# Optimization experiments

Hardware: AMD Instinct MI355X
Metric: run time of the kernel (lower is better)

## Reference

```python
"""Hybrid decoder trunk: DEPTH layers of parallel head groups (sliding-window GQA with attention sinks + HGRN2 gated linear recurrence) sharing one input and one output projection, followed by a SwiGLU FFN, with sandwich RMSNorm and gated per-layer input embeddings.

Inputs:  x (BATCH, SEQ, D_MODEL) f32, p (DEPTH, BATCH, SEQ, 256) f32, positions (BATCH, SEQ) int32, per-layer parameters stacked on a leading DEPTH axis.
Output:  (BATCH, SEQ, D_MODEL) residual stream after DEPTH layers.
"""
import jax, jax.numpy as jnp
from jax import lax
import numpy as np

D_MODEL = 2048
BATCH = 4
SEQ = 4096
DEPTH = 2

D_MIX = D_MODEL
ATTN_WIDTH = D_MIX // 2
HGRN_WIDTH = D_MIX - ATTN_WIDTH
HEAD_DIM = 64
N_Q_HEADS = ATTN_WIDTH // HEAD_DIM
N_KV_HEADS = 4
Q_PER_KV = N_Q_HEADS // N_KV_HEADS
WINDOW = 128
ATTN_BLOCK = WINDOW
ROPE_THETA = 10000.0
MASK_VALUE = -1e30
HGRN_EXPAND = 128
HGRN_HEADS = HGRN_WIDTH // HGRN_EXPAND
HGRN_VDIM = HGRN_WIDTH // HGRN_HEADS
HGRN_CHUNK = 64
D_FF = ((8 * D_MODEL // 3 + 255) // 256) * 256
D_PLE = 256
RMS_EPS = 1e-6
KV_WIDTH = N_KV_HEADS * HEAD_DIM
IN_SIZES = (ATTN_WIDTH, KV_WIDTH, KV_WIDTH, HGRN_WIDTH, HGRN_WIDTH, HGRN_WIDTH, HGRN_WIDTH)
SPLIT_POINTS = tuple(int(v) for v in np.cumsum(IN_SIZES)[:-1])
D_IN = sum(IN_SIZES)


def rms_norm(x, gain):
    xf = x.astype(jnp.float32)
    y = xf * lax.rsqrt(jnp.mean(xf * xf, axis=-1, keepdims=True) + RMS_EPS)
    return (y * gain.astype(jnp.float32)).astype(x.dtype)


def rope(x, positions):
    half = HEAD_DIM // 2
    inv_freq = ROPE_THETA ** (-jnp.arange(half, dtype=jnp.float32) / half)
    ang = positions.astype(jnp.float32)[..., None] * inv_freq
    cos = jnp.cos(ang)[:, :, None, :]
    sin = jnp.sin(ang)[:, :, None, :]
    xf = x.astype(jnp.float32)
    x1, x2 = xf[..., :half], xf[..., half:]
    out = jnp.concatenate([x1 * cos - x2 * sin, x2 * cos + x1 * sin], axis=-1)
    return out.astype(x.dtype)


def sliding_window_attention(q, k, v, sinks):
    B, S = q.shape[0], q.shape[1]
    nb = S // ATTN_BLOCK
    L = ATTN_BLOCK
    qb = q.reshape(B, nb, L, N_KV_HEADS, Q_PER_KV, HEAD_DIM)
    kb = k.reshape(B, nb, L, N_KV_HEADS, HEAD_DIM)
    vb = v.reshape(B, nb, L, N_KV_HEADS, HEAD_DIM)
    prev = lambda t: jnp.concatenate([jnp.zeros_like(t[:, :1]), t[:, :-1]], axis=1)
    kk = jnp.concatenate([prev(kb), kb], axis=2)
    vv = jnp.concatenate([prev(vb), vb], axis=2)
    scores = jnp.einsum('bnqhgd,bnkhd->bnhgqk', qb, kk,
                        preferred_element_type=jnp.float32) * (HEAD_DIM ** -0.5)
    qi = jnp.arange(L)[:, None] + L
    ki = jnp.arange(2 * L)[None, :]
    rel = qi - ki
    band = (rel >= 0) & (rel < WINDOW)
    valid = band[None] & ((jnp.arange(nb)[:, None, None] > 0) | (ki >= L)[None])
    scores = jnp.where(valid[None, :, None, None], scores, MASK_VALUE)
    sink = sinks.astype(jnp.float32).reshape(N_KV_HEADS, Q_PER_KV)[None, None, :, :, None, None]
    m = jnp.maximum(jnp.max(scores, axis=-1, keepdims=True), sink)
    e = jnp.exp(scores - m)
    probs = e / (jnp.sum(e, axis=-1, keepdims=True) + jnp.exp(sink - m))
    out = jnp.einsum('bnhgqk,bnkhd->bnqhgd', probs.astype(vv.dtype), vv)
    return out.reshape(B, S, N_Q_HEADS * HEAD_DIM)


def hgrn2_chunkwise(q, k, v, log_f):
    B, S = q.shape[0], q.shape[1]
    nc = S // HGRN_CHUNK
    C = HGRN_CHUNK

    def to_chunks(t):
        return t.astype(jnp.float32).reshape(B, nc, C, HGRN_HEADS, t.shape[-1]).transpose(1, 0, 3, 2, 4)

    qc, kc, vc, gc = to_chunks(q), to_chunks(k), to_chunks(v), to_chunks(log_f)
    causal = jnp.tril(jnp.ones((C, C), dtype=bool))

    def step(state, inp):
        q_, k_, v_, g_ = inp
        b = jnp.cumsum(g_, axis=2)
        diff = b[:, :, :, None, :] - b[:, :, None, :, :]
        decay = jnp.exp(jnp.where(causal[None, None, :, :, None], diff, MASK_VALUE))
        a = jnp.einsum('bhtk,bhsk,bhtsk->bhts', q_, k_, decay)
        o = jnp.einsum('bhts,bhsv->bhtv', a, v_) + \
            jnp.einsum('bhtk,bhkv->bhtv', q_ * jnp.exp(b), state)
        b_last = b[:, :, -1:, :]
        new_state = state * jnp.exp(b_last)[:, :, 0, :, None] + \
            jnp.einsum('bhsk,bhsv->bhkv', k_ * jnp.exp(b_last - b), v_)
        return new_state, o

    s0 = jnp.zeros((B, HGRN_HEADS, HGRN_EXPAND, HGRN_VDIM), jnp.float32)
    _, o = lax.scan(step, s0, (qc, kc, vc, gc))
    return o.transpose(1, 0, 3, 2, 4).reshape(B, S, HGRN_HEADS, HGRN_VDIM)


def hybrid_mixer(h, positions, w_in, sinks, lb, attn_gain, hgrn_gain, w_out):
    B, S = h.shape[0], h.shape[1]
    proj = h @ w_in
    q, k, v, hq, hf, hi, hg = jnp.split(proj, SPLIT_POINTS, axis=-1)
    q = rope(q.reshape(B, S, N_Q_HEADS, HEAD_DIM), positions)
    k = rope(k.reshape(B, S, N_KV_HEADS, HEAD_DIM), positions)
    v = v.reshape(B, S, N_KV_HEADS, HEAD_DIM)
    attn = rms_norm(sliding_window_attention(q, k, v, sinks), attn_gain)
    z = hf.astype(jnp.float32)
    lbf = lb.astype(jnp.float32)
    f = lbf + (1.0 - lbf) * jax.nn.sigmoid(z)
    log_f = jnp.log(f)
    k_in = (1.0 - lbf) * jax.nn.sigmoid(-z)
    hq_ = jax.nn.silu(hq.astype(jnp.float32))
    shp = (B, S, HGRN_HEADS, HGRN_EXPAND)
    o = hgrn2_chunkwise(hq_.reshape(shp), k_in.reshape(shp),
                        hi.reshape(B, S, HGRN_HEADS, HGRN_VDIM), log_f.reshape(shp))
    o = rms_norm(o, hgrn_gain.reshape(HGRN_HEADS, HGRN_VDIM)).reshape(B, S, HGRN_WIDTH)
    hgrn = (o * jax.nn.silu(hg.astype(jnp.float32))).astype(h.dtype)
    return jnp.concatenate([attn, hgrn], axis=-1) @ w_out


def setup_inputs(seed: int = 0) -> dict:
    key = jax.random.key(seed)
    ks = jax.random.split(key, 24)
    f32 = jnp.float32
    nrm = lambda k, shape, scale: jax.random.normal(k, shape, f32) * scale
    gain = lambda k, shape: 1.0 + 0.05 * jax.random.normal(k, shape, f32)
    offsets = jax.random.randint(ks[2], (BATCH, 1), 0, 1024, dtype=jnp.int32)
    positions = offsets + jnp.arange(SEQ, dtype=jnp.int32)[None, :]
    return {
        "x": nrm(ks[0], (BATCH, SEQ, D_MODEL), 1.0),
        "p": nrm(ks[1], (DEPTH, BATCH, SEQ, D_PLE), 1.0),
        "positions": positions,
        "w_in": nrm(ks[3], (DEPTH, D_MODEL, D_IN), D_MODEL ** -0.5),
        "attn_sinks": nrm(ks[4], (DEPTH, N_Q_HEADS), 1.0),
        "hgrn_lb_logits": nrm(ks[5], (DEPTH, HGRN_WIDTH), 0.5),
        "attn_out_gain": gain(ks[6], (DEPTH, ATTN_WIDTH)),
        "hgrn_out_gain": gain(ks[7], (DEPTH, HGRN_WIDTH)),
        "w_out": nrm(ks[8], (DEPTH, D_MIX, D_MODEL), D_MIX ** -0.5),
        "pre_mix_gain": gain(ks[9], (DEPTH, D_MODEL)),
        "post_mix_gain": gain(ks[10], (DEPTH, D_MODEL)),
        "pre_ffn_gain": gain(ks[11], (DEPTH, D_MODEL)),
        "post_ffn_gain": gain(ks[12], (DEPTH, D_MODEL)),
        "w_ffn_gate": nrm(ks[13], (DEPTH, D_MODEL, D_FF), D_MODEL ** -0.5),
        "w_ffn_up": nrm(ks[14], (DEPTH, D_MODEL, D_FF), D_MODEL ** -0.5),
        "w_ffn_down": nrm(ks[15], (DEPTH, D_FF, D_MODEL), D_FF ** -0.5),
        "ple_gain": gain(ks[16], (DEPTH, D_MODEL)),
        "w_ple_gate": nrm(ks[17], (DEPTH, D_MODEL, D_MODEL), D_MODEL ** -0.5),
        "w_ple_proj": nrm(ks[18], (DEPTH, D_PLE, D_MODEL), 0.5 * D_PLE ** -0.5),
    }


def reference(x, p, positions, w_in, attn_sinks, hgrn_lb_logits, attn_out_gain, hgrn_out_gain,
              w_out, pre_mix_gain, post_mix_gain, pre_ffn_gain, post_ffn_gain,
              w_ffn_gate, w_ffn_up, w_ffn_down, ple_gain, w_ple_gate, w_ple_proj):
    lb_soft = jax.nn.softmax(hgrn_lb_logits.astype(jnp.float32), axis=0)
    lower_bounds = jnp.cumsum(lb_soft, axis=0) - lb_soft[0:1]
    for i in range(DEPTH):
        h = rms_norm(x, pre_mix_gain[i])
        m = hybrid_mixer(h, positions, w_in[i], attn_sinks[i], lower_bounds[i],
                         attn_out_gain[i], hgrn_out_gain[i], w_out[i])
        x = x + rms_norm(m, post_mix_gain[i])
        h = rms_norm(x, pre_ffn_gain[i])
        f = (jax.nn.silu(h @ w_ffn_gate[i]) * (h @ w_ffn_up[i])) @ w_ffn_down[i]
        x = x + rms_norm(f, post_ffn_gain[i])
        gate = jax.nn.sigmoid(rms_norm(x, ple_gain[i]) @ w_ple_gate[i])
        x = x + (p[i] @ w_ple_proj[i]) * gate
    return x
```

## Files before the change

### kernel.hip

```cpp
#include <hip/hip_runtime.h>
#include <hip/hip_cooperative_groups.h>
#include <cstdio>
#include <cstdint>
namespace cg = cooperative_groups;

#ifndef PH
#define PH 63
#endif
#ifndef NAIVE_MIX
#define NAIVE_MIX 0
#endif

namespace pg8 {
#define PG8_LAS __attribute__((address_space(3)))
typedef unsigned short bf16_t;
typedef short bf16x8 __attribute__((ext_vector_type(8)));
typedef float f32x4 __attribute__((ext_vector_type(4)));
typedef unsigned u32x4 __attribute__((ext_vector_type(4)));
constexpr int BM = 256, BK = 64, HALF = 128, HTB = HALF * BK * 2, STAGE_BYTES = 8 * HTB, NXCD = 8, WGM = 8;

__host__ __device__ __forceinline__ int lds_byte(int r, int c) { const int st = (r >> 4) * 2 + (c >> 5), rr = r & 15, cc = c & 31, ob = rr * 64 + cc * 2; return st * 1024 + (ob ^ (((ob >> 9) & 1) << 5)); }
__host__ __device__ __forceinline__ void stage_rc(int b, int& R, int& C) { const int st = b / 1024, sb = b % 1024, swz = sb ^ (((sb >> 9) & 1) << 5); R = (st >> 1) * 16 + swz / 64; C = (st & 1) * 32 + (swz % 64) / 2; }
__host__ __device__ __forceinline__ int perm32(int rho) { const int n = rho >> 4, i = rho & 15; return 8 * (i >> 2) + 4 * n + (i & 3); }

// ... 559 lines not shown
        l += shx(l, lane, 32);
        l += __builtin_amdgcn_exp2f(sink2 - mx);
        f32x16 O[2]; O[0] = (f32x16){}; O[1] = (f32x16){};
#pragma unroll
        for (int jt = 0; jt < 5; ++jt)
#pragma unroll
            for (int sp = 0; sp < 2; ++sp) {
                const bf16x8 pf = pack8(S[jt][8 * sp], S[jt][8 * sp + 1], S[jt][8 * sp + 2], S[jt][8 * sp + 3], S[jt][8 * sp + 4], S[jt][8 * sp + 5], S[jt][8 * sp + 6], S[jt][8 * sp + 7]);
                const int kk = t0 + 32 * jt + 16 * sp + 4 * h;
#pragma unroll
                for (int dt = 0; dt < 2; ++dt) {
                    const LAS unsigned char* vrow = Vt + (32 * dt + r) * AT_VSTR + kk * 2;
                    const u32x2 lo = *(const LAS u32x2*)vrow, hi2 = *(const LAS u32x2*)(vrow + 16);
                    u32x4 w; w.x = lo.x; w.y = lo.y; w.z = hi2.x; w.w = hi2.y;
                    O[dt] = __builtin_amdgcn_mfma_f32_32x32x16_bf16(__builtin_bit_cast(bf16x8, w), pf, O[dt], 0, 0, 0);
                }
            }
        const float il = 1.0f / l; float ss = 0.f;
#pragma unroll
        for (int dt = 0; dt < 2; ++dt)
#pragma unroll
            for (int gp = 0; gp < 4; ++gp) {
                const float o0 = O[dt][4 * gp] * il, o1 = O[dt][4 * gp + 1] * il, o2 = O[dt][4 * gp + 2] * il, o3 = O[dt][4 * gp + 3] * il;
                ss += (o0 * o0 + o1 * o1) + (o2 * o2 + o3 * o3);
                u32x2 w; w.x = cvt_pk_bf16(o0, o1); w.y = cvt_pk_bf16(o2, o3);
                *(u32x2*)(qp + 32 * dt + 8 * gp + 4 * h) = w;
            }
        ss += shx(ss, lane, 32);
        if (h == 0) fx_add(ssqA + qrow, ss);
    }
    __syncthreads();
}

constexpr int HG_STR = 144;
__device__ __forceinline__ void hgrn_h1_unit(LAS unsigned char* lds, const bf16_t* KIN, const float* G, const bf16_t* HI, bf16_t* SB, float* DEC, int unit, int tid, int lane, int wave) {
    const int c = unit & 63, bh = unit >> 6, b = bh >> 3, h = bh & 7;
    const size_t row0 = (size_t)b * SEQ + c * 64;
    LAS unsigned char* Kt = lds;
    LAS unsigned char* Vt = lds + 128 * HG_STR;
    LAS float* tot = (LAS float*)(lds + 2 * 128 * HG_STR);
    const int k = tid & 127, sg = tid >> 7;
    float bl[16]; float run = 0.f;
#pragma unroll
    for (int i = 0; i < 16; ++i) { run += G[(row0 + sg * 16 + i) * 1024 + h * 128 + k]; bl[i] = run; }
    tot[sg * 128 + k] = run;
    float kv[16], vv[16];
#pragma unroll
    for (int i = 0; i < 16; ++i) { kv[i] = bf2f(KIN[(row0 + sg * 16 + i) * 1024 + h * 128 + k]); vv[i] = bf2f(HI[(row0 + sg * 16 + i) * 1024 + h * 128 + k]); }
    __syncthreads();
    const float t0 = tot[k], t1 = tot[128 + k], t2 = tot[256 + k], t3 = tot[384 + k];
    const float blast = (t0 + t1) + (t2 + t3);
    const float off = (sg > 0 ? t0 : 0.f) + (sg > 1 ? t1 : 0.f) + (sg > 2 ? t2 : 0.f);
    if (sg == 0) DEC[(size_t)unit * 128 + k] = __expf(blast);
    float kt[16];
#pragma unroll
    for (int i = 0; i < 16; ++i) kt[i] = kv[i] * __expf(blast - (bl[i] + off));
    {
        u32x4 w0, w1;
        w0.x = pk2(kt[0], kt[1]); w0.y = pk2(kt[2], kt[3]); w0.z = pk2(kt[4], kt[5]); w0.w = pk2(kt[6], kt[7]);
        w1.x = pk2(kt[8], kt[9]); w1.y = pk2(kt[10], kt[11]); w1.z = pk2(kt[12], kt[13]); w1.w = pk2(kt[14], kt[15]);
        *(LAS u32x4*)(Kt + k * HG_STR + sg * 32) = w0; *(LAS u32x4*)(Kt + k * HG_STR + sg * 32 + 16) = w1;
        w0.x = pk2(vv[0], vv[1]); w0.y = pk2(vv[2], vv[3]); w0.z = pk2(vv[4], vv[5]); w0.w = pk2(vv[6], vv[7]);
        w1.x = pk2(vv[8], vv[9]); w1.y = pk2(vv[10], vv[11]); w1.z = pk2(vv[12], vv[13]); w1.w = pk2(vv[14], vv[15]);
        *(LAS u32x4*)(Vt + k * HG_STR + sg * 32) = w0; *(LAS u32x4*)(Vt + k * HG_STR + sg * 32 + 16) = w1;
    }
    __syncthreads();
    const int vt = wave >> 1, kt0 = (wave & 1) * 2, r = lane & 31, hh = lane >> 5;
    f32x16 acc0 = {}, acc1 = {};
#pragma unroll
    for (int st = 0; st < 4; ++st) {
        const bf16x8 af = *(const LAS bf16x8*)(Vt + (32 * vt + r) * HG_STR + (16 * st + 8 * hh) * 2);
        const bf16x8 b0 = *(const LAS bf16x8*)(Kt + (32 * kt0 + r) * HG_STR + (16 * st + 8 * hh) * 2);
        const bf16x8 b1 = *(const LAS bf16x8*)(Kt + (32 * (kt0 + 1) + r) * HG_STR + (16 * st + 8 * hh) * 2);
        acc0 = __builtin_amdgcn_mfma_f32_32x32x16_bf16(af, b0, acc0, 0, 0, 0);
        acc1 = __builtin_amdgcn_mfma_f32_32x32x16_bf16(af, b1, acc1, 0, 0, 0);
    }
    bf16_t* sb = SB + (size_t)unit * 16384;
#pragma unroll
    for (int rg = 0; rg < 16; ++rg) {
        const int v = 32 * vt + crow(rg, hh);
        sb[v * 128 + 32 * kt0 + r] = (bf16_t)f2bf(acc0[rg]);
        sb[v * 128 + 32 * (kt0 + 1) + r] = (bf16_t)f2bf(acc1[rg]);
    }
    __syncthreads();
}

__device__ __forceinline__ void hgrn_scan(bf16_t* SB, const float* DEC, int gtid, int nthr) {
    for (int item = gtid; item < 32 * 128 * 32; item += nthr) {
        const int kq = item & 31, v = (item >> 5) & 127, bh = item >> 12;
        f32x4 st = (f32x4){0.f, 0.f, 0.f, 0.f};
        u32x2* p = (u32x2*)(SB + ((size_t)bh * 64 * 128 + v) * 128 + kq * 4);
        const f32x4* dp = (const f32x4*)(DEC + (size_t)bh * 64 * 128 + kq * 4);
#pragma unroll 8
        for (int c = 0; c < 64; ++c) {
            const u32x2 d = p[(size_t)c * 16384 / 4]; const f32x4 dc = dp[c * 32];
            u32x2 o; o.x = cvt_pk_bf16(st[0], st[1]); o.y = cvt_pk_bf16(st[2], st[3]);
            p[(size_t)c * 16384 / 4] = o;
            st[0] = dc[0] * st[0] + bflo(d.x); st[1] = dc[1] * st[1] + bfhi(d.x); st[2] = dc[2] * st[2] + bflo(d.y); st[3] = dc[3] * st[3] + bfhi(d.y);
        }
    }
}

constexpr int H3_BSTR = 528, H3_QSTR = 272, H3_B_OFF = 0, H3_Q_OFF = 64 * H3_BSTR, H3_K_OFF = H3_Q_OFF + 64 * H3_QSTR, H3_V_OFF = H3_K_OFF + 64 * H3_QSTR, H3_T_OFF = H3_V_OFF + 128 * HG_STR, H3_O_OFF = H3_T_OFF + 2048;
__device__ __forceinline__ void hgrn_h3_unit(LAS unsigned char* lds, bf16_t* QH, const bf16_t* KIN, const float* G, const bf16_t* HI, const bf16_t* HG, const bf16_t* SB, int unit, int tid, int lane, int wave) {
    const int c = unit & 63, bh = unit >> 6, b = bh >> 3, h = bh & 7;
    const size_t row0 = (size_t)b * SEQ + c * 64;
    LAS unsigned char* Bl = lds + H3_B_OFF;
    LAS unsigned char* Qs = lds + H3_Q_OFF;
    LAS unsigned char* Ks = lds + H3_K_OFF;
    LAS unsigned char* Vt = lds + H3_V_OFF;
    LAS float* tot = (LAS float*)(lds + H3_T_OFF);
    LAS float* osq = (LAS float*)(lds + H3_O_OFF);
    {
        const int k = tid & 127, sg = tid >> 7;
        float bl[16]; float run = 0.f;
#pragma unroll
        for (int i = 0; i < 16; ++i) { run += G[(row0 + sg * 16 + i) * 1024 + h * 128 + k]; bl[i] = run; }
        tot[sg * 128 + k] = run;
        float vv[16];
#pragma unroll
        for (int i = 0; i < 16; ++i) vv[i] = bf2f(HI[(row0 + sg * 16 + i) * 1024 + h * 128 + k]);
        u32x4 w0, w1;
        w0.x = pk2(vv[0], vv[1]); w0.y = pk2(vv[2], vv[3]); w0.z = pk2(vv[4], vv[5]); w0.w = pk2(vv[6], vv[7]);
        w1.x = pk2(vv[8], vv[9]); w1.y = pk2(vv[10], vv[11]); w1.z = pk2(vv[12], vv[13]); w1.w = pk2(vv[14], vv[15]);
        *(LAS u32x4*)(Vt + k * HG_STR + sg * 32) = w0; *(LAS u32x4*)(Vt + k * HG_STR + sg * 32 + 16) = w1;
#pragma unroll
        for (int i = 0; i < 2; ++i) {
            const int idx = tid + 512 * i, rr = idx >> 4, ch = idx & 15;
            *(LAS u32x4*)(Qs + rr * H3_QSTR + ch * 16) = *(const u32x4*)(QH + (row0 + rr) * 2048 + 1024 + h * 128 + ch * 8);
            *(LAS u32x4*)(Ks + rr * H3_QSTR + ch * 16) = *(const u32x4*)(KIN + (row0 + rr) * 1024 + h * 128 + ch * 8);
        }
        __syncthreads();
        const float t0 = tot[k], t1 = tot[128 + k], t2 = tot[256 + k];
        const float off = (sg > 0 ? t0 : 0.f) + (sg > 1 ? t1 : 0.f) + (sg > 2 ? t2 : 0.f);
#pragma unroll
        for (int i = 0; i < 16; ++i) *(LAS float*)(Bl + (sg * 16 + i) * H3_BSTR + k * 4) = bl[i] + off;
        __syncthreads();
    }
    const int i4 = wave & 3, vh = wave >> 2, fr = lane & 15, hh = lane >> 4;
    const int tq = 16 * i4 + fr;
    bf16x8 qhat[4], qtil[4];
#pragma unroll
    for (int ks = 0; ks < 4; ++ks) {
        const int k0 = 32 * ks + 8 * hh;
        const u32x4 qw = *(const LAS u32x4*)(Qs + tq * H3_QSTR + k0 * 2);
        const f32x4 b0 = *(const LAS f32x4*)(Bl + tq * H3_BSTR + k0 * 4), b1 = *(const LAS f32x4*)(Bl + tq * H3_BSTR + k0 * 4 + 16);
        f32x4 r0 = (f32x4){0.f, 0.f, 0.f, 0.f}, r1 = r0;
        if (i4 > 0) { r0 = *(const LAS f32x4*)(Bl + (16 * i4 - 1) * H3_BSTR + k0 * 4); r1 = *(const LAS f32x4*)(Bl + (16 * i4 - 1) * H3_BSTR + k0 * 4 + 16); }
        const float q[8] = {bflo(qw.x), bfhi(qw.x), bflo(qw.y), bfhi(qw.y), bflo(qw.z), bfhi(qw.z), bflo(qw.w), bfhi(qw.w)};
        const float bb[8] = {b0[0], b0[1], b0[2], b0[3], b1[0], b1[1], b1[2], b1[3]};
        const float rf[8] = {r0[0], r0[1], r0[2], r0[3], r1[0], r1[1], r1[2], r1[3]};
        float a[8], t8[8];
#pragma unroll
        for (int e = 0; e < 8; ++e) { a[e] = q[e] * __expf(bb[e] - rf[e]); t8[e] = q[e] * __expf(bb[e]); }
        qhat[ks] = pack8(a[0], a[1], a[2], a[3], a[4], a[5], a[6], a[7]);
        qtil[ks] = pack8(t8[0], t8[1], t8[2], t8[3], t8[4], t8[5], t8[6], t8[7]);
    }
    f32x4 at[4];
#pragma unroll
    for (int j = 0; j < 4; ++j) {
        at[j] = (f32x4){0.f, 0.f, 0.f, 0.f};
        if (j <= i4) {
            const int sr = 16 * j + fr;
#pragma unroll
            for (int ks = 0; ks < 4; ++ks) {
                const int k0 = 32 * ks + 8 * hh;
                const u32x4 kw = *(const LAS u32x4*)(Ks + sr * H3_QSTR + k0 * 2);
                const f32x4 b0 = *(const LAS f32x4*)(Bl + sr * H3_BSTR + k0 * 4), b1 = *(const LAS f32x4*)(Bl + sr * H3_BSTR + k0 * 4 + 16);
                f32x4 r0 = (f32x4){0.f, 0.f, 0.f, 0.f}, r1 = r0;
                if (i4 > 0) { r0 = *(const LAS f32x4*)(Bl + (16 * i4 - 1) * H3_BSTR + k0 * 4); r1 = *(const LAS f32x4*)(Bl + (16 * i4 - 1) * H3_BSTR + k0 * 4 + 16); }
                const float kk[8] = {bflo(kw.x), bfhi(kw.x), bflo(kw.y), bfhi(kw.y), bflo(kw.z), bfhi(kw.z), bflo(kw.w), bfhi(kw.w)};
                const float bb[8] = {b0[0], b0[1], b0[2], b0[3], b1[0], b1[1], b1[2], b1[3]};
                const float rf[8] = {r0[0], r0[1], r0[2], r0[3], r1[0], r1[1], r1[2], r1[3]};
                float a[8];
#pragma unroll
                for (int e = 0; e < 8; ++e) a[e] = kk[e] * __expf(fminf(rf[e] - bb[e], 80.f));
                const bf16x8 kf = pack8(a[0], a[1], a[2], a[3], a[4], a[5], a[6], a[7]);
                at[j] = __builtin_amdgcn_mfma_f32_16x16x32_bf16(kf, qhat[ks], at[j], 0, 0, 0);
            }
            if (j == i4) {
#pragma unroll
                for (int rg = 0; rg < 4; ++rg) if (4 * hh + rg > fr) at[j][rg] = 0.f;
            }
        }
    }
    f32x4 o[4];
#pragma unroll
    for (int vt = 0; vt < 4; ++vt) o[vt] = (f32x4){0.f, 0.f, 0.f, 0.f};
#pragma unroll
    for (int p = 0; p < 2; ++p) {
        if (2 * p <= i4) {
            const bf16x8 pf = pack8(at[2 * p][0], at[2 * p][1], at[2 * p][2], at[2 * p][3], at[2 * p + 1][0], at[2 * p + 1][1], at[2 * p + 1][2], at[2 * p + 1][3]);
#pragma unroll
            for (int vt = 0; vt < 4; ++vt) {
                const LAS unsigned char* vrow = Vt + (64 * vh + 16 * vt + fr) * HG_STR;
                const u32x2 lo = *(const LAS u32x2*)(vrow + (32 * p + 4 * hh) * 2), hi2 = *(const LAS u32x2*)(vrow + (32 * p + 16 + 4 * hh) * 2);
                u32x4 w; w.x = lo.x; w.y = lo.y; w.z = hi2.x; w.w = hi2.y;
                o[vt] = __builtin_amdgcn_mfma_f32_16x16x32_bf16(__builtin_bit_cast(bf16x8, w), pf, o[vt], 0, 0, 0);
            }
        }
    }
    {
        const bf16_t* sb = SB + (size_t)unit * 16384;
#pragma unroll
        for (int vt = 0; vt < 4; ++vt)
#pragma unroll
            for (int ks = 0; ks < 4; ++ks) {
                const bf16x8 sf = *(const bf16x8*)(sb + (64 * vh + 16 * vt + fr) * 128 + 32 * ks + 8 * hh);
                o[vt] = __builtin_amdgcn_mfma_f32_16x16x32_bf16(sf, qtil[ks], o[vt], 0, 0, 0);
            }
    }
    float ss = 0.f;
#pragma unroll
    for (int vt = 0; vt < 4; ++vt) ss += (o[vt][0] * o[vt][0] + o[vt][1] * o[vt][1]) + (o[vt][2] * o[vt][2] + o[vt][3] * o[vt][3]);
    ss += shx(ss, lane, 16); ss += shx(ss, lane, 32);
    if (hh == 0) osq[vh * 64 + tq] = ss;
    __syncthreads();
    const float rn = rsqrtf((osq[tq] + osq[64 + tq]) * (1.0f / 128.0f) + EPS);
#pragma unroll
    for (int vt = 0; vt < 4; ++vt) {
        const int v = 64 * vh + 16 * vt + 4 * hh;
        const u32x2 gw = *(const u32x2*)(HG + (row0 + tq) * 1024 + h * 128 + v);
        u32x2 w; w.x = cvt_pk_bf16(o[vt][0] * rn * bflo(gw.x), o[vt][1] * rn * bfhi(gw.x)); w.y = cvt_pk_bf16(o[vt][2] * rn * bflo(gw.y), o[vt][3] * rn * bfhi(gw.y));
        *(u32x2*)(QH + (row0 + tq) * 2048 + 1024 + h * 128 + v) = w;
    }
    __syncthreads();
}


#define XB_TMO      128
#define XB_XCNT(j)  (256  + 64 * (j))
#define XB_XSUB(j)  (1280 + 64 * (j))
#define XB_XGEN(j)  (2304 + 64 * (j))
#define XB_TOP      3328
#define XB_TOPGEN   3392
#define XCD_BAR_WORDS 3456
#define XB_SPIN_CAP (1u << 22)
__device__ __forceinline__ unsigned xb_ld(unsigned* p)              { return __hip_atomic_load(p, __ATOMIC_RELAXED, __HIP_MEMORY_SCOPE_AGENT); }
__device__ __forceinline__ unsigned xb_add(unsigned* p, unsigned v) { return __hip_atomic_fetch_add(p, v, __ATOMIC_RELAXED, __HIP_MEMORY_SCOPE_AGENT); }
__device__ __forceinline__ unsigned xb_xcc_id() { return (unsigned)__builtin_amdgcn_s_getreg((3 << 11) | 20) & 0xFu; }
#define XB_SPIN(cond, bar) do { unsigned _sp = 0; while (cond) { __builtin_amdgcn_s_sleep(1); \
    if ((++_sp & 255u) == 0u) { if (xb_ld(&(bar)[XB_TMO])) break; if (_sp > XB_SPIN_CAP) { atomicAdd(&(bar)[XB_TMO], 1u); break; } } } } while (0)
struct XcdBarrier { unsigned* bar; unsigned x; volatile LAS unsigned* st; };
__device__ __forceinline__ XcdBarrier xcd_barrier_post(unsigned* bar, volatile LAS unsigned* st) {
    XcdBarrier b; b.bar = bar; b.x = xb_xcc_id(); b.st = st;
    if (threadIdx.x == 0) (void)xb_add(&bar[XB_XCNT(b.x)], 1u);
    return b;
}
__device__ __forceinline__ void xcd_barrier_complete(unsigned* bar, unsigned x, unsigned& nloc, unsigned& nx) {
    const unsigned G = gridDim.x * gridDim.y * gridDim.z;
    unsigned sum, cnt, mine, sp = 0u;
    for (;;) {
        sum = 0u; cnt = 0u; mine = 0u;
#pragma unroll
        for (unsigned j = 0; j < 16; ++j) { const unsigned c = xb_ld(&bar[XB_XCNT(j)]); sum += c; cnt += (c > 0u) ? 1u : 0u; mine = (j == x) ? c : mine; }
        if (sum == G) break;
        __builtin_amdgcn_s_sleep(1);
        if ((++sp & 255u) == 0u) { if (xb_ld(&bar[XB_TMO])) break; if (sp > XB_SPIN_CAP) { atomicAdd(&bar[XB_TMO], 1u); break; } }
    }
    nloc = mine > 0u ? mine : 1u; nx = cnt > 0u ? cnt : 1u;
}
// ... 103 lines not shown
        }
    }
    { PHASE_IDS();
    for (int row = gw; row < T; row += ngw) {
        float ss = 0.f;
#pragma unroll
        for (int j = 0; j < 4; ++j) {
            const int c = j * 512 + lane * 8; const size_t off = (size_t)row * 2048 + c;
            const f32x4 x0 = *(const f32x4*)(x_in + off), x1 = *(const f32x4*)(x_in + off + 4);
            u32x4 w; w.x = pk2(x0[0], x0[1]); w.y = pk2(x0[2], x0[3]); w.z = pk2(x1[0], x1[1]); w.w = pk2(x1[2], x1[3]);
            *(u32x4*)(HA + off) = w;
            ss += (x0[0] * x0[0] + x0[1] * x0[1]) + (x0[2] * x0[2] + x0[3] * x0[3]) + (x1[0] * x1[0] + x1[1] * x1[1]) + (x1[2] * x1[2] + x1[3] * x1[3]);
        }
        ss = wave_sum(ss, lane);
        if (lane == 0) stat[(SQ_X + 0) * T + row] = fx_enc(ss);
    } }
    grid.sync();
    const XcdBarrier xbar = xcd_barrier_post(barw, xst);
#define GSYNC() xcd_barrier(xbar)

    for (int l = 0; l < DEPTH; ++l) {
        unsigned char* wl = ws + WS_W + (size_t)l * WL_SIZE;
        u64* ssqX = stat + (SQ_X + l) * T; u64* ssqA = stat + (SQ_A + l) * T; u64* ssqM = stat + (SQ_M + l) * T;
        u64* ssq2 = stat + (SQ_2 + l) * T; u64* ssqF = stat + (SQ_F + l) * T; u64* ssq3 = stat + (SQ_3 + l) * T;
        {
            PHASE_IDS(); pg8::Gemm g{l == 0 ? HA : (const bf16_t*)(ws + WS_W + (size_t)(l - 1) * WL_SIZE), (const bf16_t*)(wl + WL_IN), T, DIN, DM}; pg8::StaticOrder S; S.init(T, DIN, G, bx);
            EpiIn E{0, ssqX, cs, lbt + l * 1024, QH, Kb, Vb, Gb, KIN, HI, HG};
            if (PH & 1) pg8::gemm_phase<EpiIn, pg8::StaticOrder, true, true>(lds, g, S, E, tid);
        }
        GSYNC();
#if !NAIVE_MIX
        { PHASE_IDS();
          for (int u = bx; u < 512; u += G) attn_unit(lds, QH, Kb, Vb, sinks + l * 16, ssqA, u, tid, lane, wave);
          for (int u = bx; u < 2048; u += G) hgrn_h1_unit(lds, KIN, Gb, HI, SBuf, DEC, u, tid, lane, wave); }
        GSYNC();
        { PHASE_IDS(); hgrn_scan(SBuf, DEC, gtid, nthr); }
        GSYNC();
        { PHASE_IDS();
          for (int u = bx; u < 2048; u += G) hgrn_h3_unit(lds, QH, KIN, Gb, HI, HG, SBuf, u, tid, lane, wave); }
        GSYNC();
#else
        { PHASE_IDS();
        if (bx < 64 && wave == 0) hgrn_naive(QH, KIN, Gb, HI, tmpO, bx, lane);
        attn_naive(QH, Kb, Vb, sinks + l * 16, ssqA, gtid, nthr); }
        GSYNC();
        { PHASE_IDS(); hgrn_norm_naive(tmpO, HG, QH, gw, ngw, lane); }
        GSYNC();
#endif
        {
            PHASE_IDS(); pg8::Gemm g{QH, (const bf16_t*)(wl + WL_OUT), T, DM, DM}; pg8::StaticOrder S; S.init(T, DM, G, bx);
            EpiRowSsq<true> E{16, Mb, ssqM, ssqA};
            if (PH & 2) pg8::gemm_phase<EpiRowSsq<true>, pg8::StaticOrder, true, true>(lds, g, S, E, tid);
        }
        GSYNC();
        { PHASE_IDS();
          if (l == 0) row_phase<true>(x_in, nullptr, Mb, ssqM, post_mix + l * DM, HA, ssq2, gw, ngw, lane);
          else row_phase<false>(nullptr, (const bf16_t*)(ws + WS_W + (size_t)(l - 1) * WL_SIZE), Mb, ssqM, post_mix + l * DM, HA, ssq2, gw, ngw, lane); }
        GSYNC();
        {
            PHASE_IDS(); pg8::Gemm g{HA, (const bf16_t*)(wl + WL_GU), T, 2 * DFF, DM}; pg8::StaticOrder S; S.init(T, 2 * DFF, G, bx);
            EpiGU E{0, ssq2, ACT};
            if (PH & 4) pg8::gemm_phase<EpiGU, pg8::StaticOrder, true, true>(lds, g, S, E, tid);
        }
        GSYNC();
        {
            PHASE_IDS(); pg8::Gemm g{ACT, (const bf16_t*)(wl + WL_DOWN), T, DM, DFF}; pg8::StaticOrder S; S.init(T, DM, G, bx);
            EpiRowSsq<false> E{0, Fb, ssqF, nullptr};
            if (PH & 8) pg8::gemm_phase<EpiRowSsq<false>, pg8::StaticOrder, true, true>(lds, g, S, E, tid);
        }
        GSYNC();
        { PHASE_IDS(); row_phase<false>(nullptr, HA, Fb, ssqF, post_ffn + l * DM, HA, ssq3, gw, ngw, lane); }
        GSYNC();
// ... 35 lines not shown
```

Baseline: 4.102 ms.

## Software-pipeline HGRN chunk units by prefetching next unit's global loads into registers

The per-unit HGRN intra-chunk functions become persistent phase loops that issue global loads for the next unit (gate cumsum inputs, K, V, Q) into registers while the current unit runs its LDS staging and MFMA work. Global reads of the state buffer and the output gate are also hoisted ahead of the compute. The __syncthreads calls are replaced by a raw lgkmcnt wait plus s_barrier, which does not wait on outstanding vector-memory loads. V values stay as raw bf16 bits instead of a float round-trip. The aim is to hide global memory latency, at the cost of higher register pressure and possibly lower occupancy.

```diff
diff --git a/kernel.hip b/kernel.hip
--- a/kernel.hip
+++ b/kernel.hip
@@ -615,57 +615,62 @@
     __syncthreads();
 }
 
+#define LBAR() asm volatile("s_waitcnt lgkmcnt(0)\n\ts_barrier" ::: "memory")
 constexpr int HG_STR = 144;
-__device__ __forceinline__ void hgrn_h1_unit(LAS unsigned char* lds, const bf16_t* KIN, const float* G, const bf16_t* HI, bf16_t* SB, float* DEC, int unit, int tid, int lane, int wave) {
-    const int c = unit & 63, bh = unit >> 6, b = bh >> 3, h = bh & 7;
-    const size_t row0 = (size_t)b * SEQ + c * 64;
+__device__ __forceinline__ void hgrn_h1_phase(LAS unsigned char* lds, const bf16_t* KIN, const float* G, const bf16_t* HI, bf16_t* SB, float* DEC, int bx, int Gd, int tid, int lane, int wave) {
     LAS unsigned char* Kt = lds;
     LAS unsigned char* Vt = lds + 128 * HG_STR;
     LAS float* tot = (LAS float*)(lds + 2 * 128 * HG_STR);
     const int k = tid & 127, sg = tid >> 7;
-    float bl[16]; float run = 0.f;
-#pragma unroll
-    for (int i = 0; i < 16; ++i) { run += G[(row0 + sg * 16 + i) * 1024 + h * 128 + k]; bl[i] = run; }
-    tot[sg * 128 + k] = run;
-    float kv[16], vv[16];
-#pragma unroll
-    for (int i = 0; i < 16; ++i) { kv[i] = bf2f(KIN[(row0 + sg * 16 + i) * 1024 + h * 128 + k]); vv[i] = bf2f(HI[(row0 + sg * 16 + i) * 1024 + h * 128 + k]); }
-    __syncthreads();
-    const float t0 = tot[k], t1 = tot[128 + k], t2 = tot[256 + k], t3 = tot[384 + k];
-    const float blast = (t0 + t1) + (t2 + t3);
-    const float off = (sg > 0 ? t0 : 0.f) + (sg > 1 ? t1 : 0.f) + (sg > 2 ? t2 : 0.f);
-    if (sg == 0) DEC[(size_t)unit * 128 + k] = __expf(blast);
-    float kt[16];
-#pragma unroll
-    for (int i = 0; i < 16; ++i) kt[i] = kv[i] * __expf(blast - (bl[i] + off));
-    {
-        u32x4 w0, w1;
-        w0.x = pk2(kt[0], kt[1]); w0.y = pk2(kt[2], kt[3]); w0.z = pk2(kt[4], kt[5]); w0.w = pk2(kt[6], kt[7]);
-        w1.x = pk2(kt[8], kt[9]); w1.y = pk2(kt[10], kt[11]); w1.z = pk2(kt[12], kt[13]); w1.w = pk2(kt[14], kt[15]);
-        *(LAS u32x4*)(Kt + k * HG_STR + sg * 32) = w0; *(LAS u32x4*)(Kt + k * HG_STR + sg * 32 + 16) = w1;
-        w0.x = pk2(vv[0], vv[1]); w0.y = pk2(vv[2], vv[3]); w0.z = pk2(vv[4], vv[5]); w0.w = pk2(vv[6], vv[7]);
-        w1.x = pk2(vv[8], vv[9]); w1.y = pk2(vv[10], vv[11]); w1.z = pk2(vv[12], vv[13]); w1.w = pk2(vv[14], vv[15]);
-        *(LAS u32x4*)(Vt + k * HG_STR + sg * 32) = w0; *(LAS u32x4*)(Vt + k * HG_STR + sg * 32 + 16) = w1;
-    }
-    __syncthreads();
-    const int vt = wave >> 1, kt0 = (wave & 1) * 2, r = lane & 31, hh = lane >> 5;
-    f32x16 acc0 = {}, acc1 = {};
-#pragma unroll
-    for (int st = 0; st < 4; ++st) {
-        const bf16x8 af = *(const LAS bf16x8*)(Vt + (32 * vt + r) * HG_STR + (16 * st + 8 * hh) * 2);
-        const bf16x8 b0 = *(const LAS bf16x8*)(Kt + (32 * kt0 + r) * HG_STR + (16 * st + 8 * hh) * 2);
-        const bf16x8 b1 = *(const LAS bf16x8*)(Kt + (32 * (kt0 + 1) + r) * HG_STR + (16 * st + 8 * hh) * 2);
-        acc0 = __builtin_amdgcn_mfma_f32_32x32x16_bf16(af, b0, acc0, 0, 0, 0);
-        acc1 = __builtin_amdgcn_mfma_f32_32x32x16_bf16(af, b1, acc1, 0, 0, 0);
-    }
-    bf16_t* sb = SB + (size_t)unit * 16384;
-#pragma unroll
-    for (int rg = 0; rg < 16; ++rg) {
-        const int v = 32 * vt + crow(rg, hh);
-        sb[v * 128 + 32 * kt0 + r] = (bf16_t)f2bf(acc0[rg]);
-        sb[v * 128 + 32 * (kt0 + 1) + r] = (bf16_t)f2bf(acc1[rg]);
-    }
-    __syncthreads();
+    float g[16]; unsigned kr[16], vr[16];
+#define H1_LOAD(U) do { const int c_ = (U) & 63, bh_ = (U) >> 6; const size_t r0_ = (size_t)(bh_ >> 3) * SEQ + c_ * 64 + sg * 16; const int col_ = (bh_ & 7) * 128 + k; \
+        _Pragma("unroll") for (int i = 0; i < 16; ++i) { g[i] = G[(r0_ + i) * 1024 + col_]; kr[i] = KIN[(r0_ + i) * 1024 + col_]; vr[i] = HI[(r0_ + i) * 1024 + col_]; } } while (0)
+    int u = bx;
+    if (u < 2048) H1_LOAD(u);
+    for (; u < 2048; u += Gd) {
+        float bl[16]; float run = 0.f;
+#pragma unroll
+        for (int i = 0; i < 16; ++i) { run += g[i]; bl[i] = run; }
+        tot[sg * 128 + k] = run;
+        LBAR();
+        const float t0 = tot[k], t1 = tot[128 + k], t2 = tot[256 + k], t3 = tot[384 + k];
+        const float blast = (t0 + t1) + (t2 + t3);
+        const float off = (sg > 0 ? t0 : 0.f) + (sg > 1 ? t1 : 0.f) + (sg > 2 ? t2 : 0.f);
+        if (sg == 0) DEC[(size_t)u * 128 + k] = __expf(blast);
+        float kt[16];
+#pragma unroll
+        for (int i = 0; i < 16; ++i) kt[i] = bf2f(kr[i]) * __expf(blast - (bl[i] + off));
+        {
+            u32x4 w0, w1;
+            w0.x = pk2(kt[0], kt[1]); w0.y = pk2(kt[2], kt[3]); w0.z = pk2(kt[4], kt[5]); w0.w = pk2(kt[6], kt[7]);
+            w1.x = pk2(kt[8], kt[9]); w1.y = pk2(kt[10], kt[11]); w1.z = pk2(kt[12], kt[13]); w1.w = pk2(kt[14], kt[15]);
+            *(LAS u32x4*)(Kt + k * HG_STR + sg * 32) = w0; *(LAS u32x4*)(Kt + k * HG_STR + sg * 32 + 16) = w1;
+            w0.x = vr[0] | (vr[1] << 16); w0.y = vr[2] | (vr[3] << 16); w0.z = vr[4] | (vr[5] << 16); w0.w = vr[6] | (vr[7] << 16);
+            w1.x = vr[8] | (vr[9] << 16); w1.y = vr[10] | (vr[11] << 16); w1.z = vr[12] | (vr[13] << 16); w1.w = vr[14] | (vr[15] << 16);
+            *(LAS u32x4*)(Vt + k * HG_STR + sg * 32) = w0; *(LAS u32x4*)(Vt + k * HG_STR + sg * 32 + 16) = w1;
+        }
+        if (u + Gd < 2048) H1_LOAD(u + Gd);
+        LBAR();
+        const int vt = wave >> 1, kt0 = (wave & 1) * 2, r = lane & 31, hh = lane >> 5;
+        f32x16 acc0 = {}, acc1 = {};
+#pragma unroll
+        for (int st = 0; st < 4; ++st) {
+            const bf16x8 af = *(const LAS bf16x8*)(Vt + (32 * vt + r) * HG_STR + (16 * st + 8 * hh) * 2);
+            const bf16x8 b0 = *(const LAS bf16x8*)(Kt + (32 * kt0 + r) * HG_STR + (16 * st + 8 * hh) * 2);
+            const bf16x8 b1 = *(const LAS bf16x8*)(Kt + (32 * (kt0 + 1) + r) * HG_STR + (16 * st + 8 * hh) * 2);
+            acc0 = __builtin_amdgcn_mfma_f32_32x32x16_bf16(af, b0, acc0, 0, 0, 0);
+            acc1 = __builtin_amdgcn_mfma_f32_32x32x16_bf16(af, b1, acc1, 0, 0, 0);
+        }
+        bf16_t* sb = SB + (size_t)u * 16384;
+#pragma unroll
+        for (int rg = 0; rg < 16; ++rg) {
+            const int v = 32 * vt + crow(rg, hh);
+            sb[v * 128 + 32 * kt0 + r] = (bf16_t)f2bf(acc0[rg]);
+            sb[v * 128 + 32 * (kt0 + 1) + r] = (bf16_t)f2bf(acc1[rg]);
+        }
+    }
+    LBAR();
+#undef H1_LOAD
 }
 
 __device__ __forceinline__ void hgrn_scan(bf16_t* SB, const float* DEC, int gtid, int nthr) {
@@ -685,131 +690,143 @@
 }
 
 constexpr int H3_BSTR = 528, H3_QSTR = 272, H3_B_OFF = 0, H3_Q_OFF = 64 * H3_BSTR, H3_K_OFF = H3_Q_OFF + 64 * H3_QSTR, H3_V_OFF = H3_K_OFF + 64 * H3_QSTR, H3_T_OFF = H3_V_OFF + 128 * HG_STR, H3_O_OFF = H3_T_OFF + 2048;
-__device__ __forceinline__ void hgrn_h3_unit(LAS unsigned char* lds, bf16_t* QH, const bf16_t* KIN, const float* G, const bf16_t* HI, const bf16_t* HG, const bf16_t* SB, int unit, int tid, int lane, int wave) {
-    const int c = unit & 63, bh = unit >> 6, b = bh >> 3, h = bh & 7;
-    const size_t row0 = (size_t)b * SEQ + c * 64;
+__device__ __forceinline__ void hgrn_h3_phase(LAS unsigned char* lds, bf16_t* QH, const bf16_t* KIN, const float* G, const bf16_t* HI, const bf16_t* HG, const bf16_t* SB, int bx, int Gd, int tid, int lane, int wave) {
     LAS unsigned char* Bl = lds + H3_B_OFF;
     LAS unsigned char* Qs = lds + H3_Q_OFF;
     LAS unsigned char* Ks = lds + H3_K_OFF;
     LAS unsigned char* Vt = lds + H3_V_OFF;
     LAS float* tot = (LAS float*)(lds + H3_T_OFF);
     LAS float* osq = (LAS float*)(lds + H3_O_OFF);
-    {
-        const int k = tid & 127, sg = tid >> 7;
-        float bl[16]; float run = 0.f;
-#pragma unroll
-        for (int i = 0; i < 16; ++i) { run += G[(row0 + sg * 16 + i) * 1024 + h * 128 + k]; bl[i] = run; }
-        tot[sg * 128 + k] = run;
-        float vv[16];
-#pragma unroll
-        for (int i = 0; i < 16; ++i) vv[i] = bf2f(HI[(row0 + sg * 16 + i) * 1024 + h * 128 + k]);
-        u32x4 w0, w1;
-        w0.x = pk2(vv[0], vv[1]); w0.y = pk2(vv[2], vv[3]); w0.z = pk2(vv[4], vv[5]); w0.w = pk2(vv[6], vv[7]);
-        w1.x = pk2(vv[8], vv[9]); w1.y = pk2(vv[10], vv[11]); w1.z = pk2(vv[12], vv[13]); w1.w = pk2(vv[14], vv[15]);
-        *(LAS u32x4*)(Vt + k * HG_STR + sg * 32) = w0; *(LAS u32x4*)(Vt + k * HG_STR + sg * 32 + 16) = w1;
-#pragma unroll
-        for (int i = 0; i < 2; ++i) {
-            const int idx = tid + 512 * i, rr = idx >> 4, ch = idx & 15;
-            *(LAS u32x4*)(Qs + rr * H3_QSTR + ch * 16) = *(const u32x4*)(QH + (row0 + rr) * 2048 + 1024 + h * 128 + ch * 8);
-            *(LAS u32x4*)(Ks + rr * H3_QSTR + ch * 16) = *(const u32x4*)(KIN + (row0 + rr) * 1024 + h * 128 + ch * 8);
-        }
-        __syncthreads();
-        const float t0 = tot[k], t1 = tot[128 + k], t2 = tot[256 + k];
-        const float off = (sg > 0 ? t0 : 0.f) + (sg > 1 ? t1 : 0.f) + (sg > 2 ? t2 : 0.f);
-#pragma unroll
-        for (int i = 0; i < 16; ++i) *(LAS float*)(Bl + (sg * 16 + i) * H3_BSTR + k * 4) = bl[i] + off;
-        __syncthreads();
-    }
+    const int k = tid & 127, sg = tid >> 7;
     const int i4 = wave & 3, vh = wave >> 2, fr = lane & 15, hh = lane >> 4;
     const int tq = 16 * i4 + fr;
-    bf16x8 qhat[4], qtil[4];
-#pragma unroll
-    for (int ks = 0; ks < 4; ++ks) {
-        const int k0 = 32 * ks + 8 * hh;
-        const u32x4 qw = *(const LAS u32x4*)(Qs + tq * H3_QSTR + k0 * 2);
-        const f32x4 b0 = *(const LAS f32x4*)(Bl + tq * H3_BSTR + k0 * 4), b1 = *(const LAS f32x4*)(Bl + tq * H3_BSTR + k0 * 4 + 16);
-        f32x4 r0 = (f32x4){0.f, 0.f, 0.f, 0.f}, r1 = r0;
-        if (i4 > 0) { r0 = *(const LAS f32x4*)(Bl + (16 * i4 - 1) * H3_BSTR + k0 * 4); r1 = *(const LAS f32x4*)(Bl + (16 * i4 - 1) * H3_BSTR + k0 * 4 + 16); }
-        const float q[8] = {bflo(qw.x), bfhi(qw.x), bflo(qw.y), bfhi(qw.y), bflo(qw.z), bfhi(qw.z), bflo(qw.w), bfhi(qw.w)};
-        const float bb[8] = {b0[0], b0[1], b0[2], b0[3], b1[0], b1[1], b1[2], b1[3]};
-        const float rf[8] = {r0[0], r0[1], r0[2], r0[3], r1[0], r1[1], r1[2], r1[3]};
-        float a[8], t8[8];
-#pragma unroll
-        for (int e = 0; e < 8; ++e) { a[e] = q[e] * __expf(bb[e] - rf[e]); t8[e] = q[e] * __expf(bb[e]); }
-        qhat[ks] = pack8(a[0], a[1], a[2], a[3], a[4], a[5], a[6], a[7]);
-        qtil[ks] = pack8(t8[0], t8[1], t8[2], t8[3], t8[4], t8[5], t8[6], t8[7]);
-    }
-    f32x4 at[4];
-#pragma unroll
-    for (int j = 0; j < 4; ++j) {
-        at[j] = (f32x4){0.f, 0.f, 0.f, 0.f};
-        if (j <= i4) {
-            const int sr = 16 * j + fr;
-#pragma unroll
-            for (int ks = 0; ks < 4; ++ks) {
-                const int k0 = 32 * ks + 8 * hh;
-                const u32x4 kw = *(const LAS u32x4*)(Ks + sr * H3_QSTR + k0 * 2);
-                const f32x4 b0 = *(const LAS f32x4*)(Bl + sr * H3_BSTR + k0 * 4), b1 = *(const LAS f32x4*)(Bl + sr * H3_BSTR + k0 * 4 + 16);
-                f32x4 r0 = (f32x4){0.f, 0.f, 0.f, 0.f}, r1 = r0;
-                if (i4 > 0) { r0 = *(const LAS f32x4*)(Bl + (16 * i4 - 1) * H3_BSTR + k0 * 4); r1 = *(const LAS f32x4*)(Bl + (16 * i4 - 1) * H3_BSTR + k0 * 4 + 16); }
-                const float kk[8] = {bflo(kw.x), bfhi(kw.x), bflo(kw.y), bfhi(kw.y), bflo(kw.z), bfhi(kw.z), bflo(kw.w), bfhi(kw.w)};
-                const float bb[8] = {b0[0], b0[1], b0[2], b0[3], b1[0], b1[1], b1[2], b1[3]};
-                const float rf[8] = {r0[0], r0[1], r0[2], r0[3], r1[0], r1[1], r1[2], r1[3]};
-                float a[8];
-#pragma unroll
-                for (int e = 0; e < 8; ++e) a[e] = kk[e] * __expf(fminf(rf[e] - bb[e], 80.f));
-                const bf16x8 kf = pack8(a[0], a[1], a[2], a[3], a[4], a[5], a[6], a[7]);
-                at[j] = __builtin_amdgcn_mfma_f32_16x16x32_bf16(kf, qhat[ks], at[j], 0, 0, 0);
-            }
-            if (j == i4) {
-#pragma unroll
-                for (int rg = 0; rg < 4; ++rg) if (4 * hh + rg > fr) at[j][rg] = 0.f;
-            }
-        }
-    }
-    f32x4 o[4];
-#pragma unroll
-    for (int vt = 0; vt < 4; ++vt) o[vt] = (f32x4){0.f, 0.f, 0.f, 0.f};
-#pragma unroll
-    for (int p = 0; p < 2; ++p) {
-        if (2 * p <= i4) {
-            const bf16x8 pf = pack8(at[2 * p][0], at[2 * p][1], at[2 * p][2], at[2 * p][3], at[2 * p + 1][0], at[2 * p + 1][1], at[2 * p + 1][2], at[2 * p + 1][3]);
-#pragma unroll
-            for (int vt = 0; vt < 4; ++vt) {
-                const LAS unsigned char* vrow = Vt + (64 * vh + 16 * vt + fr) * HG_STR;
-                const u32x2 lo = *(const LAS u32x2*)(vrow + (32 * p + 4 * hh) * 2), hi2 = *(const LAS u32x2*)(vrow + (32 * p + 16 + 4 * hh) * 2);
-                u32x4 w; w.x = lo.x; w.y = lo.y; w.z = hi2.x; w.w = hi2.y;
-                o[vt] = __builtin_amdgcn_mfma_f32_16x16x32_bf16(__builtin_bit_cast(bf16x8, w), pf, o[vt], 0, 0, 0);
-            }
-        }
-    }
-    {
-        const bf16_t* sb = SB + (size_t)unit * 16384;
+    float g[16]; unsigned vr[16]; u32x4 qv[2], kv[2];
+#define H3_LOAD(U) do { const int c_ = (U) & 63, bh_ = (U) >> 6; const size_t rb_ = (size_t)(bh_ >> 3) * SEQ + c_ * 64; const int hc_ = (bh_ & 7) * 128; \
+        _Pragma("unroll") for (int i = 0; i < 16; ++i) { g[i] = G[(rb_ + sg * 16 + i) * 1024 + hc_ + k]; vr[i] = HI[(rb_ + sg * 16 + i) * 1024 + hc_ + k]; } \
+        _Pragma("unroll") for (int i = 0; i < 2; ++i) { const int idx_ = tid + 512 * i, rr_ = idx_ >> 4, ch_ = idx_ & 15; \
+            qv[i] = *(const u32x4*)(QH + (rb_ + rr_) * 2048 + 1024 + hc_ + ch_ * 8); kv[i] = *(const u32x4*)(KIN + (rb_ + rr_) * 1024 + hc_ + ch_ * 8); } } while (0)
+    int u = bx;
+    if (u < 2048) H3_LOAD(u);
+    for (; u < 2048; u += Gd) {
+        const int c = u & 63, bh = u >> 6, b = bh >> 3, h = bh & 7;
+        const size_t row0 = (size_t)b * SEQ + c * 64;
+        float bl[16];
+        {
+            float run = 0.f;
+#pragma unroll
+            for (int i = 0; i < 16; ++i) { run += g[i]; bl[i] = run; }
+            tot[sg * 128 + k] = run;
+            u32x4 w0, w1;
+            w0.x = vr[0] | (vr[1] << 16); w0.y = vr[2] | (vr[3] << 16); w0.z = vr[4] | (vr[5] << 16); w0.w = vr[6] | (vr[7] << 16);
+            w1.x = vr[8] | (vr[9] << 16); w1.y = vr[10] | (vr[11] << 16); w1.z = vr[12] | (vr[13] << 16); w1.w = vr[14] | (vr[15] << 16);
+            *(LAS u32x4*)(Vt + k * HG_STR + sg * 32) = w0; *(LAS u32x4*)(Vt + k * HG_STR + sg * 32 + 16) = w1;
+#pragma unroll
+            for (int i = 0; i < 2; ++i) { const int idx = tid + 512 * i, rr = idx >> 4, ch = idx & 15;
+                *(LAS u32x4*)(Qs + rr * H3_QSTR + ch * 16) = qv[i]; *(LAS u32x4*)(Ks + rr * H3_QSTR + ch * 16) = kv[i]; }
+        }
+        LBAR();
+        {
+            const float t0 = tot[k], t1 = tot[128 + k], t2 = tot[256 + k];
+            const float off = (sg > 0 ? t0 : 0.f) + (sg > 1 ? t1 : 0.f) + (sg > 2 ? t2 : 0.f);
+#pragma unroll
+            for (int i = 0; i < 16; ++i) *(LAS float*)(Bl + (sg * 16 + i) * H3_BSTR + k * 4) = bl[i] + off;
+        }
+        if (u + Gd < 2048) H3_LOAD(u + Gd);
+        LBAR();
+        bf16x8 sf[4][4];
+        {
+            const bf16_t* sb = SB + (size_t)u * 16384;
+#pragma unroll
+            for (int vt = 0; vt < 4; ++vt)
+#pragma unroll
+                for (int ks = 0; ks < 4; ++ks) sf[vt][ks] = *(const bf16x8*)(sb + (64 * vh + 16 * vt + fr) * 128 + 32 * ks + 8 * hh);
+        }
+        u32x2 gate[4];
+#pragma unroll
+        for (int vt = 0; vt < 4; ++vt) gate[vt] = *(const u32x2*)(HG + (row0 + tq) * 1024 + h * 128 + 64 * vh + 16 * vt + 4 * hh);
+        bf16x8 qhat[4], qtil[4];
+#pragma unroll
+        for (int ks = 0; ks < 4; ++ks) {
+            const int k0 = 32 * ks + 8 * hh;
+            const u32x4 qw = *(const LAS u32x4*)(Qs + tq * H3_QSTR + k0 * 2);
+            const f32x4 b0 = *(const LAS f32x4*)(Bl + tq * H3_BSTR + k0 * 4), b1 = *(const LAS f32x4*)(Bl + tq * H3_BSTR + k0 * 4 + 16);
+            f32x4 r0 = (f32x4){0.f, 0.f, 0.f, 0.f}, r1 = r0;
+            if (i4 > 0) { r0 = *(const LAS f32x4*)(Bl + (16 * i4 - 1) * H3_BSTR + k0 * 4); r1 = *(const LAS f32x4*)(Bl + (16 * i4 - 1) * H3_BSTR + k0 * 4 + 16); }
+            const float q[8] = {bflo(qw.x), bfhi(qw.x), bflo(qw.y), bfhi(qw.y), bflo(qw.z), bfhi(qw.z), bflo(qw.w), bfhi(qw.w)};
+            const float bb[8] = {b0[0], b0[1], b0[2], b0[3], b1[0], b1[1], b1[2], b1[3]};
+            const float rf[8] = {r0[0], r0[1], r0[2], r0[3], r1[0], r1[1], r1[2], r1[3]};
+            float a[8], t8[8];
+#pragma unroll
+            for (int e = 0; e < 8; ++e) { a[e] = q[e] * __expf(bb[e] - rf[e]); t8[e] = q[e] * __expf(bb[e]); }
+            qhat[ks] = pack8(a[0], a[1], a[2], a[3], a[4], a[5], a[6], a[7]);
+            qtil[ks] = pack8(t8[0], t8[1], t8[2], t8[3], t8[4], t8[5], t8[6], t8[7]);
+        }
+        f32x4 at[4];
+#pragma unroll
+        for (int j = 0; j < 4; ++j) {
+            at[j] = (f32x4){0.f, 0.f, 0.f, 0.f};
+            if (j <= i4) {
+                const int sr = 16 * j + fr;
+#pragma unroll
+                for (int ks = 0; ks < 4; ++ks) {
+                    const int k0 = 32 * ks + 8 * hh;
+                    const u32x4 kw = *(const LAS u32x4*)(Ks + sr * H3_QSTR + k0 * 2);
+                    const f32x4 b0 = *(const LAS f32x4*)(Bl + sr * H3_BSTR + k0 * 4), b1 = *(const LAS f32x4*)(Bl + sr * H3_BSTR + k0 * 4 + 16);
+                    f32x4 r0 = (f32x4){0.f, 0.f, 0.f, 0.f}, r1 = r0;
+                    if (i4 > 0) { r0 = *(const LAS f32x4*)(Bl + (16 * i4 - 1) * H3_BSTR + k0 * 4); r1 = *(const LAS f32x4*)(Bl + (16 * i4 - 1) * H3_BSTR + k0 * 4 + 16); }
+                    const float kk[8] = {bflo(kw.x), bfhi(kw.x), bflo(kw.y), bfhi(kw.y), bflo(kw.z), bfhi(kw.z), bflo(kw.w), bfhi(kw.w)};
+                    const float bb[8] = {b0[0], b0[1], b0[2], b0[3], b1[0], b1[1], b1[2], b1[3]};
+                    const float rf[8] = {r0[0], r0[1], r0[2], r0[3], r1[0], r1[1], r1[2], r1[3]};
+                    float a[8];
+#pragma unroll
+                    for (int e = 0; e < 8; ++e) a[e] = kk[e] * __expf(fminf(rf[e] - bb[e], 80.f));
+                    const bf16x8 kf = pack8(a[0], a[1], a[2], a[3], a[4], a[5], a[6], a[7]);
+                    at[j] = __builtin_amdgcn_mfma_f32_16x16x32_bf16(kf, qhat[ks], at[j], 0, 0, 0);
+                }
+                if (j == i4) {
+#pragma unroll
+                    for (int rg = 0; rg < 4; ++rg) if (4 * hh + rg > fr) at[j][rg] = 0.f;
+                }
+            }
+        }
+        f32x4 o[4];
+#pragma unroll
+        for (int vt = 0; vt < 4; ++vt) o[vt] = (f32x4){0.f, 0.f, 0.f, 0.f};
+#pragma unroll
+        for (int p = 0; p < 2; ++p) {
+            if (2 * p <= i4) {
+                const bf16x8 pf = pack8(at[2 * p][0], at[2 * p][1], at[2 * p][2], at[2 * p][3], at[2 * p + 1][0], at[2 * p + 1][1], at[2 * p + 1][2], at[2 * p + 1][3]);
+#pragma unroll
+                for (int vt = 0; vt < 4; ++vt) {
+                    const LAS unsigned char* vrow = Vt + (64 * vh + 16 * vt + fr) * HG_STR;
+                    const u32x2 lo = *(const LAS u32x2*)(vrow + (32 * p + 4 * hh) * 2), hi2 = *(const LAS u32x2*)(vrow + (32 * p + 16 + 4 * hh) * 2);
+                    u32x4 w; w.x = lo.x; w.y = lo.y; w.z = hi2.x; w.w = hi2.y;
+                    o[vt] = __builtin_amdgcn_mfma_f32_16x16x32_bf16(__builtin_bit_cast(bf16x8, w), pf, o[vt], 0, 0, 0);
+                }
+            }
+        }
 #pragma unroll
         for (int vt = 0; vt < 4; ++vt)
 #pragma unroll
-            for (int ks = 0; ks < 4; ++ks) {
-                const bf16x8 sf = *(const bf16x8*)(sb + (64 * vh + 16 * vt + fr) * 128 + 32 * ks + 8 * hh);
-                o[vt] = __builtin_amdgcn_mfma_f32_16x16x32_bf16(sf, qtil[ks], o[vt], 0, 0, 0);
-            }
-    }
-    float ss = 0.f;
-#pragma unroll
-    for (int vt = 0; vt < 4; ++vt) ss += (o[vt][0] * o[vt][0] + o[vt][1] * o[vt][1]) + (o[vt][2] * o[vt][2] + o[vt][3] * o[vt][3]);
-    ss += shx(ss, lane, 16); ss += shx(ss, lane, 32);
-    if (hh == 0) osq[vh * 64 + tq] = ss;
-    __syncthreads();
-    const float rn = rsqrtf((osq[tq] + osq[64 + tq]) * (1.0f / 128.0f) + EPS);
-#pragma unroll
-    for (int vt = 0; vt < 4; ++vt) {
-        const int v = 64 * vh + 16 * vt + 4 * hh;
-        const u32x2 gw = *(const u32x2*)(HG + (row0 + tq) * 1024 + h * 128 + v);
-        u32x2 w; w.x = cvt_pk_bf16(o[vt][0] * rn * bflo(gw.x), o[vt][1] * rn * bfhi(gw.x)); w.y = cvt_pk_bf16(o[vt][2] * rn * bflo(gw.y), o[vt][3] * rn * bfhi(gw.y));
-        *(u32x2*)(QH + (row0 + tq) * 2048 + 1024 + h * 128 + v) = w;
-    }
-    __syncthreads();
-}
-
+            for (int ks = 0; ks < 4; ++ks) o[vt] = __builtin_amdgcn_mfma_f32_16x16x32_bf16(sf[vt][ks], qtil[ks], o[vt], 0, 0, 0);
+        float ss = 0.f;
+#pragma unroll
+        for (int vt = 0; vt < 4; ++vt) ss += (o[vt][0] * o[vt][0] + o[vt][1] * o[vt][1]) + (o[vt][2] * o[vt][2] + o[vt][3] * o[vt][3]);
+        ss += shx(ss, lane, 16); ss += shx(ss, lane, 32);
+        if (hh == 0) osq[vh * 64 + tq] = ss;
+        LBAR();
+        const float rn = rsqrtf((osq[tq] + osq[64 + tq]) * (1.0f / 128.0f) + EPS);
+#pragma unroll
+        for (int vt = 0; vt < 4; ++vt) {
+            const int v = 64 * vh + 16 * vt + 4 * hh;
+            const u32x2 gw = gate[vt];
+            u32x2 w; w.x = cvt_pk_bf16(o[vt][0] * rn * bflo(gw.x), o[vt][1] * rn * bfhi(gw.x)); w.y = cvt_pk_bf16(o[vt][2] * rn * bflo(gw.y), o[vt][3] * rn * bfhi(gw.y));
+            *(u32x2*)(QH + (row0 + tq) * 2048 + 1024 + h * 128 + v) = w;
+        }
+    }
+    LBAR();
+#undef H3_LOAD
+}
 
 #define XB_TMO      128
 #define XB_XCNT(j)  (256  + 64 * (j))
@@ -979,12 +996,12 @@
 #if !NAIVE_MIX
         { PHASE_IDS();
           for (int u = bx; u < 512; u += G) attn_unit(lds, QH, Kb, Vb, sinks + l * 16, ssqA, u, tid, lane, wave);
-          for (int u = bx; u < 2048; u += G) hgrn_h1_unit(lds, KIN, Gb, HI, SBuf, DEC, u, tid, lane, wave); }
+          hgrn_h1_phase(lds, KIN, Gb, HI, SBuf, DEC, bx, G, tid, lane, wave); }
         GSYNC();
         { PHASE_IDS(); hgrn_scan(SBuf, DEC, gtid, nthr); }
         GSYNC();
         { PHASE_IDS();
-          for (int u = bx; u < 2048; u += G) hgrn_h3_unit(lds, QH, KIN, Gb, HI, HG, SBuf, u, tid, lane, wave); }
+          hgrn_h3_phase(lds, QH, KIN, Gb, HI, HG, SBuf, bx, G, tid, lane, wave); }
         GSYNC();
 #else
         { PHASE_IDS();
```

New measurement: 4.012 ms. -2.2%, faster.
